# Kernel optimization log

Measured on AMD Instinct MI355X. Metric: run time of the kernel, lower is better.

## Reference

```python
import math
import jax
import jax.numpy as jnp
from jax import lax

D_MODEL = 2048
BATCH = 2
SEQ = 8192
DEPTH = 4

GRID_W = 64
CTX_LEN = 256
A_HEADS = 8
A_HEAD_DIM = 128
A_WIDTH = A_HEADS * A_HEAD_DIM
B_HEADS = 8
B_HEAD_DIM = 128
B_WIDTH = B_HEADS * B_HEAD_DIM
SHORT_CONV = 4
CHUNK = 64
RNN_WIDTH = D_MODEL
RNN_BLOCKS = 8
RNN_BLOCK = RNN_WIDTH // RNN_BLOCKS
RNN_CONV = 4
RG_C = 8.0
FFN_HIDDEN = ((8 * D_MODEL + 3 * 256 - 1) // (3 * 256)) * 256
N_EVEN = (DEPTH + 1) // 2
N_ODD = DEPTH // 2
DN_ALPHA = (2 * DEPTH) ** 0.25
DN_BETA = (8 * DEPTH) ** -0.25
EPS = 1e-6
EVEN_SPLIT_SIZES = (A_WIDTH, A_WIDTH, A_WIDTH, A_WIDTH, A_WIDTH, B_WIDTH, B_WIDTH, B_WIDTH, B_WIDTH, 2 * B_HEADS, 2 * B_HEADS)
EVEN_IN = 5 * A_WIDTH + 4 * B_WIDTH + 4 * B_HEADS


def _layer_norm(x, g, b):
    xf = x.astype(jnp.float32)
    mu = jnp.mean(xf, axis=-1, keepdims=True)
    var = jnp.mean(jnp.square(xf - mu), axis=-1, keepdims=True)
    return ((xf - mu) * lax.rsqrt(var + EPS) * g + b).astype(x.dtype)


def _rms_heads(o, w):
    of = o.astype(jnp.float32)
    of = of * lax.rsqrt(jnp.mean(jnp.square(of), axis=-1, keepdims=True) + EPS)
    return (of.reshape(o.shape[:2] + (-1,)) * w).astype(o.dtype)


def _l2norm(t):
    tf = t.astype(jnp.float32)
    return (tf * lax.rsqrt(jnp.sum(jnp.square(tf), axis=-1, keepdims=True) + EPS)).astype(t.dtype)


def _dwconv(x, w):
    k_w = w.shape[0]
    t_len = x.shape[1]
    left = k_w // 2
    xp = jnp.pad(x, ((0, 0), (left, k_w - 1 - left), (0, 0)))
    out = xp[:, 0:t_len] * w[0]
    for k in range(1, k_w):
        out = out + xp[:, k:k + t_len] * w[k]
    return out


def _split_cols(p, sizes):
    out, start = [], 0
    for s in sizes:
        out.append(p[..., start:start + s])
        start += s
    return out


def _to_chunks(t):
    bsz, t_len = t.shape[:2]
    t = t.reshape((bsz, t_len // CHUNK, CHUNK) + t.shape[2:])
    return jnp.swapaxes(jnp.moveaxis(t, 1, 0), 2, 3)


def _from_chunks(o):
    o = jnp.moveaxis(jnp.swapaxes(o, 2, 3), 0, 1)
    return o.reshape((o.shape[0], -1) + o.shape[3:])


def _hgrn2_scan(q, k, log_f, v, s0):
    dt = v.dtype
    q, k, log_f, v = (_to_chunks(t.astype(jnp.float32)) for t in (q, k, log_f, v))
    g_cum = jnp.cumsum(log_f, axis=-2)
    causal = jnp.tril(jnp.ones((CHUNK, CHUNK), dtype=bool))

    def step(s, inp):
        qc, kc, gc, vc = inp
        diff = gc[..., :, None, :] - gc[..., None, :, :]
        decay = jnp.exp(jnp.where(causal[:, :, None], diff, -jnp.inf))
        scores = jnp.einsum('bhtc,bhsc,bhtsc->bhts', qc, kc, decay)
        o = jnp.einsum('bhtc,bhcv->bhtv', qc * jnp.exp(gc), s) + jnp.einsum('bhts,bhsv->bhtv', scores, vc)
        g_last = gc[..., -1:, :]
        s = jnp.exp(g_last[..., 0, :])[..., None] * s + jnp.einsum('bhsc,bhsv->bhcv', kc * jnp.exp(g_last - gc), vc)
        return s, o

    s_final, o = lax.scan(step, s0, (q, k, g_cum, v))
    return _from_chunks(o).astype(dt), s_final


def _gdn_scan(q, k, v, g, beta, s0):
    dt = v.dtype
    dv = v.shape[-1]
    q, k, v, g, beta = (_to_chunks(t.astype(jnp.float32)) for t in (q, k, v, g, beta))
    g_cum = jnp.cumsum(g, axis=-1)
    causal = jnp.tril(jnp.ones((CHUNK, CHUNK), dtype=bool))
    strict = jnp.tril(jnp.ones((CHUNK, CHUNK), dtype=bool), -1)
    decay = jnp.exp(jnp.where(causal, g_cum[..., :, None] - g_cum[..., None, :], -jnp.inf))
    kb = k * beta[..., None]
    a_mat = jnp.where(strict, jnp.einsum('nbhtd,nbhsd->nbhts', kb, k) * decay, 0.0)
    rhs = jnp.concatenate([v * beta[..., None], kb * jnp.exp(g_cum)[..., None]], axis=-1)
    sol = lax.linalg.triangular_solve(jnp.eye(CHUNK, dtype=jnp.float32) + a_mat, rhs, left_side=True, lower=True)
    u, w = sol[..., :dv], sol[..., dv:]
    attn = jnp.einsum('nbhtd,nbhsd->nbhts', q, k) * decay

    def step(s, inp):
        qc, kc, gc, uc, wc, ac = inp
        v_new = uc - jnp.einsum('bhtc,bhcv->bhtv', wc, s)
        o = jnp.einsum('bhtc,bhcv->bhtv', qc * jnp.exp(gc)[..., None], s) + jnp.einsum('bhts,bhsv->bhtv', ac, v_new)
        g_last = gc[..., -1:]
        s = jnp.exp(g_last)[..., None] * s + jnp.einsum('bhsc,bhsv->bhcv', kc * jnp.exp(g_last - gc)[..., None], v_new)
        return s, o

    s_final, o = lax.scan(step, s0, (q, k, g_cum, u, w, attn))
    return _from_chunks(o).astype(dt), s_final


def _linear_scan(log_a, b, h0):
    dt = b.dtype
    a = jnp.exp(log_a.astype(jnp.float32))
    b = b.astype(jnp.float32)
    b = b.at[:, 0].add(a[:, 0] * h0)

    def combine(left, right):
        return left[0] * right[0], right[0] * left[1] + right[1]

    _, h = lax.associative_scan(combine, (a, b), axis=1)
    return h.astype(dt), h[:, -1]


def _bidir(scan_fn, ctx_fwd, ctx_bwd, lat_fwd, lat_bwd, s0):
    rev = lambda args: tuple(jnp.flip(t, axis=1) for t in args)
    oc_f, sc_f = scan_fn(*ctx_fwd, s0)
    ol_f, _ = scan_fn(*lat_fwd, sc_f)
    oc_b, sc_b = scan_fn(*rev(ctx_bwd), s0)
    ol_b, _ = scan_fn(*rev(lat_bwd), sc_b)
    return oc_f + jnp.flip(oc_b, axis=1), ol_f + jnp.flip(ol_b, axis=1)


def _even_prep(h, w_in, conv_w, a_log, dt_bias, lb):
    bsz, t_len = h.shape[:2]
    heads = lambda t, n: t.reshape(bsz, t_len, n, -1)
    aq, ai, af_fwd, af_bwd, ag, bq, bk, bv, bz, ba, bb = _split_cols(h @ w_in, EVEN_SPLIT_SIZES)
    a_q = heads(jax.nn.silu(aq), A_HEADS) * A_HEAD_DIM ** -0.5
    a_v = heads(ai, A_HEADS)
    hgrn = []
    for f_pre in (af_fwd, af_bwd):
        log_f = heads(jnp.log(lb + (1.0 - lb) * jax.nn.sigmoid(f_pre)), A_HEADS)
        hgrn.append((a_q, -jnp.expm1(log_f), log_f, a_v))
    qkv = jax.nn.silu(_dwconv(jnp.concatenate([bq, bk, bv], axis=-1), conv_w))
    bq, bk, bv = jnp.split(qkv, 3, axis=-1)
    b_q = _l2norm(heads(bq, B_HEADS)) * B_HEAD_DIM ** -0.5
    b_k = _l2norm(heads(bk, B_HEADS))
    b_v = heads(bv, B_HEADS)
    g = -jnp.exp(a_log) * jax.nn.softplus(ba.reshape(bsz, t_len, 2, B_HEADS) + dt_bias)
    beta = jax.nn.sigmoid(bb.reshape(bsz, t_len, 2, B_HEADS))
    gdn = [(b_q, b_k, b_v, g[:, :, d], beta[:, :, d]) for d in range(2)]
    return hgrn, gdn, ag, bz


def _even_mixer(hx, hc, w_in, conv_w, a_log, dt_bias, lb, norm_a, norm_b, w_out, need_ctx):
    bsz = hx.shape[0]
    hgrn_x, gdn_x, ag_x, bz_x = _even_prep(hx, w_in, conv_w, a_log, dt_bias, lb)
    hgrn_c, gdn_c, ag_c, bz_c = _even_prep(hc, w_in, conv_w, a_log, dt_bias, lb)
    s0_a = jnp.zeros((bsz, A_HEADS, A_HEAD_DIM, A_HEAD_DIM), jnp.float32)
    s0_b = jnp.zeros((bsz, B_HEADS, B_HEAD_DIM, B_HEAD_DIM), jnp.float32)
    oa_c, oa_x = _bidir(_hgrn2_scan, hgrn_c[0], hgrn_c[1], hgrn_x[0], hgrn_x[1], s0_a)
    ob_c, ob_x = _bidir(_gdn_scan, gdn_c[0], gdn_c[1], gdn_x[0], gdn_x[1], s0_b)

    def merge(oa, ob, ag, bz):
        ya = _rms_heads(oa, norm_a) * jax.nn.silu(ag)
        yb = _rms_heads(ob, norm_b) * jax.nn.silu(bz)
        return jnp.concatenate([ya, yb], axis=-1) @ w_out

    yx = merge(oa_x, ob_x, ag_x, bz_x)
    yc = merge(oa_c, ob_c, ag_c, bz_c) if need_ctx else None
    return yx, yc


def _odd_prep(h, w_in, conv_w, conv_b, gate_w, gate_b, lam):
    bsz, t_len = h.shape[:2]
    y_br, x_br = jnp.split(h @ w_in, 2, axis=-1)
    xc = _dwconv(x_br, conv_w) + conv_b
    gates = jnp.einsum('btnk,dgnkj->dgbtnj', xc.reshape(bsz, t_len, RNN_BLOCKS, RNN_BLOCK), gate_w)
    gates = gates.reshape(2, 2, bsz, t_len, RNN_WIDTH) + gate_b[:, :, None, None, :]
    r = jax.nn.sigmoid(gates[:, 0])
    i = jax.nn.sigmoid(gates[:, 1])
    log_a = -RG_C * r * jax.nn.softplus(-lam)[:, None, None, :]
    b = jnp.sqrt(-jnp.expm1(2.0 * log_a)) * (i * xc)
    return jax.nn.gelu(y_br), [(log_a[d], b[d]) for d in range(2)]


def _odd_mixer(hx, hc, w_in, conv_w, conv_b, gate_w, gate_b, lam, w_out, need_ctx):
    bsz, n_tok = hx.shape[:2]
    rows = n_tok // GRID_W
    hx_col = hx.reshape(bsz, rows, GRID_W, -1).transpose(0, 2, 1, 3).reshape(bsz, n_tok, -1)
    gx, dx = _odd_prep(hx_col, w_in, conv_w, conv_b, gate_w, gate_b, lam)
    gc, dc = _odd_prep(hc, w_in, conv_w, conv_b, gate_w, gate_b, lam)
    h0 = jnp.zeros((bsz, RNN_WIDTH), jnp.float32)
    rc, rx = _bidir(_linear_scan, dc[0], dc[1], dx[0], dx[1], h0)
    yx = ((gx * rx) @ w_out).reshape(bsz, GRID_W, rows, -1).transpose(0, 2, 1, 3).reshape(bsz, n_tok, -1)
    yc = (gc * rc) @ w_out if need_ctx else None
    return yx, yc


def _ffn(h, w_gu, w_down):
    gte, up = jnp.split(h @ w_gu, 2, axis=-1)
    return (jax.nn.silu(gte) * up) @ w_down


def _modulation(cond, w, b):
    return jnp.split(jax.nn.silu(cond) @ w + b, 6, axis=-1)


def setup_inputs(seed: int = 0) -> dict:
    key = jax.random.key(seed)
    ks = jax.random.split(key, 32)
    f32 = jnp.float32
    nrm = lambda i, shape, s: jax.random.normal(ks[i], shape, f32) * s
    a_log = jnp.log(jax.random.uniform(ks[20], (N_EVEN, 2, B_HEADS), f32, 1.0, 16.0))
    dt = jnp.exp(jax.random.uniform(ks[21], (N_EVEN, 2, B_HEADS), f32, math.log(1e-3), math.log(1e-1)))
    dt_bias = dt + jnp.log(-jnp.expm1(-dt))
    a_pow = jax.random.uniform(ks[22], (N_ODD, 2, RNN_WIDTH), f32, 0.9, 0.999) ** (1.0 / RG_C)
    lam = jnp.log(a_pow) - jnp.log1p(-a_pow)
# ... rest of the reference not shown
```

## Files before the change

### kernel.hip

```cpp
#include <hip/hip_runtime.h>
#include <cstdio>
#include <cstdint>
#ifndef MK_ONE_LAUNCH
#define MK_ONE_LAUNCH 1
#endif
namespace pg8 {
#define PG8_LAS __attribute__((address_space(3)))
typedef unsigned short bf16_t;
typedef short bf16x8 __attribute__((ext_vector_type(8)));
typedef float f32x4 __attribute__((ext_vector_type(4)));
typedef unsigned u32x4 __attribute__((ext_vector_type(4)));
typedef unsigned u32x2 __attribute__((ext_vector_type(2)));
constexpr int BM = 256, BK = 64, HALF = 128, HTB = HALF * BK * 2  , STAGE_BYTES = 8 * HTB, NXCD = 8, WGM = 8;
__host__ __device__ __forceinline__ int lds_byte(int r, int c) { const int st = (r >> 4) * 2 + (c >> 5), rr = r & 15, cc = c & 31, ob = rr * 64 + cc * 2; return st * 1024 + (ob ^ (((ob >> 9) & 1) << 5)); }
__host__ __device__ __forceinline__ void stage_rc(int b, int& R, int& C) { const int st = b / 1024, sb = b % 1024, swz = sb ^ (((sb >> 9) & 1) << 5); R = (st >> 1) * 16 + swz / 64; C = (st & 1) * 32 + (swz % 64) / 2; }
__host__ __device__ __forceinline__ int perm32(int rho) { const int n = rho >> 4, i = rho & 15; return 8 * (i >> 2) + 4 * n + (i & 3); }

struct Unit { int pm, pn, ka; };
struct Gemm { const bf16_t* A; const bf16_t* Bt; int M, N, K, lda, ldb; };

struct StaticOrder {
    int nM, nN, nwg, G, c;
    __host__ __device__ void init(int M, int N, int G_, int c_) { nM = M / BM; nN = N / BM; nwg = nM * nN; G = G_; c = c_; }
    __host__ __device__ bool next(int i, Unit& u) const {
// ... 513 lines not shown
    for (int i = gt; i < 4 * 3 * 12288; i += NT) { const int l = i / 36864, n = i % 12288; float s = a.in[5][l * 12288 + n];
#pragma unroll
        for (int kp = 0; kp < 8; ++kp) s += PART[(size_t)kp * 147456 + i];
        MOD[i] = s; }
    for (int i = gt; i < 2048; i += NT) { const int c = i & 1023; LB[i] = i < 1024 ? 0.f : sigm(a.in[14][1024 + c] - a.in[14][c]); }
}
__device__ __forceinline__ void store_hx(bf16* HX, int orow, const f32x4 (&v)[8], const float* sh, const float* sc, int lane) {
    unsigned long long* o8 = (unsigned long long*)(HX + (size_t)orow * D) + lane;
#pragma unroll
    for (int j = 0; j < 8; ++j) { const f32x4 s = *(const f32x4*)(sc + 4 * (lane + 64 * j)), h = *(const f32x4*)(sh + 4 * (lane + 64 * j)); const f32x4 y = v[j] * (s + 1.0f) + h;
        o8[64 * j] = (unsigned long long)pk2(y[0], y[1]) | ((unsigned long long)pk2(y[2], y[3]) << 32); }
}
__device__ __forceinline__ void ph_mod0(Frame& F, const Args& a) {
    const float* MOD = (const float*)(a.ws + WS_MOD); bf16* HX = (bf16*)(a.ws + WS_HX);
    for (int row = F.gw; row < M; row += F.NGW) {
        const float* p = row < MX ? a.in[0] + (size_t)row * D : a.in[2] + (size_t)(row - MX) * D; f32x4 v[8];
#pragma unroll
        for (int j = 0; j < 8; ++j) v[j] = *(const f32x4*)(p + 4 * (F.lane + 64 * j));
        const float* md = MOD + (size_t)mod_index(row) * 12288;
        store_hx(HX, row, v, md, md + D, F.lane);
    }
}
__device__ __forceinline__ void ph_ln(Frame& F, float* buf, int nrows, const float* g, const float* b, float* dout, bf16* HX, const float* modsh, const float* modsc, int permute) {
    for (int row = F.gw; row < nrows; row += F.NGW) {
        float* p = buf + (size_t)row * D; f32x4 v[8]; float s = 0.f;
#pragma unroll
        for (int j = 0; j < 8; ++j) { v[j] = *(const f32x4*)(p + 4 * (F.lane + 64 * j)); s += (v[j][0] + v[j][1]) + (v[j][2] + v[j][3]); }
        const float mean = wave_sum(s) * (1.f / D); float q = 0.f;
#pragma unroll
        for (int j = 0; j < 8; ++j) { v[j] = v[j] - mean; q += (v[j][0] * v[j][0] + v[j][1] * v[j][1]) + (v[j][2] * v[j][2] + v[j][3] * v[j][3]); }
        const float rstd = 1.f / sqrtf(wave_sum(q) * (1.f / D) + LN_EPS);
        float* o = dout ? dout + (size_t)row * D : p;
#pragma unroll
        for (int j = 0; j < 8; ++j) { const f32x4 gg = *(const f32x4*)(g + 4 * (F.lane + 64 * j)), bb = *(const f32x4*)(b + 4 * (F.lane + 64 * j)); v[j] = v[j] * rstd * gg + bb; *(f32x4*)(o + 4 * (F.lane + 64 * j)) = v[j]; }
        if (HX) { const int mi = mod_index(row); store_hx(HX, permute ? perm_row(row) : row, v, modsh + (size_t)mi * 12288, modsc + (size_t)mi * 12288, F.lane); }
    }
}
__device__ __forceinline__ void seg_bounds(int r, int& lo, int& hi) { if (r < MX) { lo = r & ~(SEQ - 1); hi = lo + SEQ; } else { lo = MX + ((r - MX) & ~(CTXL - 1)); hi = lo + CTXL; } }
__device__ __forceinline__ float row16_sum(float v) { v += __shfl_xor(v, 1); v += __shfl_xor(v, 2); v += __shfl_xor(v, 4); v += __shfl_xor(v, 8); return v; }
template <int MODE> __device__ __forceinline__ void ph_conv(Frame& F, const Args& a, int j) {
    constexpr int NG = MODE == 0 ? 6 : 4, LDI = MODE == 0 ? 3072 : D;
    const bf16* X = (const bf16*)(a.ws + (MODE == 0 ? WS_QKVB : WS_XBR));
    const float* cw = MODE == 0 ? a.in[11] + (size_t)j * 4 * 3072 : a.in[19] + (size_t)j * 4 * D;
    for (int it = F.gw; it < (M / 16) * NG; it += F.NGW) {
        const int si = it / NG, kg = it - si * NG, r0 = si * 16, ch = kg * 512 + 8 * F.lane;
        int lo, hi; seg_bounds(r0, lo, hi);
        float w[4][8];
#pragma unroll
        for (int k = 0; k < 4; ++k) { const f32x4 w0 = *(const f32x4*)(cw + k * LDI + ch), w1 = *(const f32x4*)(cw + k * LDI + ch + 4);
#pragma unroll
            for (int c = 0; c < 4; ++c) { w[k][c] = w0[c]; w[k][4 + c] = w1[c]; } }
        float bias[8];
#pragma unroll
        for (int c = 0; c < 8; ++c) bias[c] = 0.f;
        if (MODE == 1) { const float* cb = a.in[20] + (size_t)j * D + ch; const f32x4 b0 = *(const f32x4*)cb, b1 = *(const f32x4*)(cb + 4);
#pragma unroll
            for (int c = 0; c < 4; ++c) { bias[c] = b0[c]; bias[4 + c] = b1[c]; } }
        u32x4 xr[19];
// ... 144 lines not shown
        o += __shfl_xor(o, 16); o += __shfl_xor(o, 32);
        if (kq == 0) ob[(size_t)row * AW] = (bf16)f2bf(o);
    }
}
__device__ __forceinline__ void ph_even_scan(Frame& F, const Args& a) {
    unsigned char* ws = a.ws;
    if (F.wave == 0) { for (int wi = blockIdx.x; wi < 256; wi += F.G) hgrn_wave(wi, F.lane, (const bf16*)(ws + WS_QA), (const float*)(ws + WS_LF), (const bf16*)(ws + WS_VA), (bf16*)(ws + WS_OA)); }
    else if (F.wave == 1) { for (int wi = blockIdx.x; wi < 256; wi += F.G) gdn_wave(wi, F.lane, (const bf16*)(ws + WS_QB), (const bf16*)(ws + WS_KB), (const bf16*)(ws + WS_VB), (const float*)(ws + WS_GB), (bf16*)(ws + WS_OB)); }
}
typedef short bf16x8 __attribute__((ext_vector_type(8)));
typedef short bf16x4 __attribute__((ext_vector_type(4)));
constexpr int NCHUNK = (CTXL + SEQ) / 16;
constexpr int NCHH = 32 * NCHUNK;
constexpr int HREC = 9216;
constexpr int HQ_OFF = 0, HK_OFF = 4096, HP_OFF = 8192, HD_OFF = 8704;
constexpr int GREC = 17152;
constexpr int GW_OFF = 0, GQ_OFF = 4096, GK_OFF = 8192, GU_OFF = 12288, GAT_OFF = 16384, GAL_OFF = 16896;
__device__ __forceinline__ unsigned cvtpk(float lo, float hi) { return pg8::cvt_pk_bf16(lo, hi); }
template <int N> __device__ __forceinline__ float row_shr(float x) { return __builtin_bit_cast(float, __builtin_amdgcn_update_dpp(0, __builtin_bit_cast(int, x), 0x110 + N, 0xf, 0xf, true)); }
__device__ __forceinline__ float row_prefix(float x) { x += row_shr<1>(x); x += row_shr<2>(x); x += row_shr<4>(x); x += row_shr<8>(x); return x; }
__device__ __forceinline__ float rdlane(float x, int l) { return __builtin_bit_cast(float, __builtin_amdgcn_readlane(__builtin_bit_cast(int, x), l)); }
__device__ __forceinline__ bf16x8 mk8(unsigned a, unsigned b, unsigned c, unsigned d) { return __builtin_bit_cast(bf16x8, (u32x4){a, b, c, d}); }
__device__ __forceinline__ bf16x4 mk4(unsigned a, unsigned b) { return __builtin_bit_cast(bf16x4, (u32x2){a, b}); }
#define MFMA32(a, b, c) __builtin_amdgcn_mfma_f32_16x16x32_bf16((a), (b), (c), 0, 0, 0)
#define MFMA16(a, b, c) __builtin_amdgcn_mfma_f32_16x16x16bf16_1k((a), (b), (c), 0, 0, 0)

__device__ __forceinline__ void hgrn_s1(int chh, int lane, unsigned char* ws) {
    const int chain = chh / NCHUNK, ci = chh - chain * NCHUNK, b = chain >> 4, h = (chain >> 1) & 7, dir = chain & 1, i = lane & 15, g = lane >> 4;
    const int row = seq_row(b, dir, ci * 16 + i);
    const bf16* qrow = (const bf16*)(ws + WS_QA) + (size_t)row * AW + h * 128 + 4 * g;
    const float* frow = (const float*)(ws + WS_LF) + (size_t)dir * M * AW + (size_t)row * AW + h * 128 + 4 * g;
    unsigned char* rec = ws + WS_HREC + (size_t)chh * HREC;
    bf16* hk = (bf16*)(rec + HK_OFF) + (16 * (i >> 2)) * 4 + (i & 3);
    f32x4 pacc = {0.f, 0.f, 0.f, 0.f};
#pragma unroll
    for (int s = 0; s < 4; ++s) {
        u32x2 qv[2]; f32x4 fv[2];
#pragma unroll
        for (int hh = 0; hh < 2; ++hh) { qv[hh] = *(const u32x2*)(qrow + 32 * s + 16 * hh); fv[hh] = *(const f32x4*)(frow + 32 * s + 16 * hh); }
        float qt[8], kh[8];
#pragma unroll
        for (int hh = 0; hh < 2; ++hh) { f32x4 ddv;
#pragma unroll
            for (int j = 0; j < 4; ++j) { const int idx = 4 * hh + j; const float lf = fv[hh][j], gc = row_prefix(lf), gl = __shfl(gc, (lane & 48) | 15);
                const float eg = __expf(gc), einv = __builtin_amdgcn_rcpf(eg), f = __expf(lf), dd = __expf(gl);
                const unsigned qw = qv[hh][j >> 1]; const float q = (j & 1) ? bfhi(qw) : bflo(qw);
                qt[idx] = q * eg; kh[idx] = (1.f - f) * einv; ddv[j] = dd;
// ... 52 lines not shown
        for (int s = 0; s < t; ++s) { const float a = rdlane(Areg[t & 3], s + 16 * (t >> 2));
            xu[t][0] -= a * xu[s][0]; xu[t][1] -= a * xu[s][1]; xw[t][0] -= a * xw[s][0]; xw[t][1] -= a * xw[s][1]; }
#pragma unroll
    for (int e = 0; e < 2; ++e) { const int c = 2 * lane + e, t16 = c >> 4, m = c & 15;
        const int ks = c >> 5, slot = 4 * ((c >> 4) & 1) + (c & 3), gq = (c >> 2) & 3;
#pragma unroll
        for (int gp = 0; gp < 4; ++gp) {
            *(u32x2*)(rec + GU_OFF + ((t16 * 64 + m + 16 * gp) * 4) * 2) = (u32x2){cvtpk(xu[4 * gp][e], xu[4 * gp + 1][e]), cvtpk(xu[4 * gp + 2][e], xu[4 * gp + 3][e])};
            *(u32x2*)(rec + GK_OFF + ((t16 * 64 + m + 16 * gp) * 4) * 2) = (u32x2){cvtpk(kt[4 * gp][e], kt[4 * gp + 1][e]), cvtpk(kt[4 * gp + 2][e], kt[4 * gp + 3][e])}; }
#pragma unroll
        for (int t = 0; t < 16; ++t) *(bf16*)(rec + GW_OFF + (((ks * 64 + t + 16 * gq) * 8) + slot) * 2) = (bf16)f2bf(xw[t][e]); }
}
__device__ __forceinline__ void ph_even_s1(Frame& F, const Args& a) {
    for (int chh = F.gw; chh < NCHH; chh += F.NGW) {
#ifndef EXP_B
        hgrn_s1(chh, F.lane, a.ws);
#endif
#ifndef EXP_A
        gdn_s1(chh, F.lane, a.ws);
#endif
    }
}

#ifndef MK_TOUCH
#define MK_TOUCH 1
#endif
constexpr int PFD = 6;
__device__ __forceinline__ void touch(const unsigned char* p0, const unsigned char* p1, LAS unsigned char* scr) {
#if MK_TOUCH
    __builtin_amdgcn_global_load_lds((const unsigned*)p0, (LAS unsigned*)scr, 4, 0, 0);
    __builtin_amdgcn_global_load_lds((const unsigned*)p1, (LAS unsigned*)(scr + 256), 4, 0, 0);
#endif
}
typedef float f32x2v __attribute__((ext_vector_type(2)));
struct HSet { bf16x8 q[4]; bf16x4 p; bf16x4 v; f32x2v dpre; };
__device__ __forceinline__ void hgrn_load(HSet& R, const unsigned char* rec, const bf16* va, int row0, int stp, int lane, int g) {
#pragma unroll
    for (int s = 0; s < 4; ++s) R.q[s] = *(const bf16x8*)(rec + HQ_OFF + (s * 64 + lane) * 16);
    R.p = *(const bf16x4*)(rec + HP_OFF + lane * 8); R.dpre = *(const f32x2v*)(rec + HD_OFF + lane * 8);
#pragma unroll
    for (int j = 0; j < 4; ++j) R.v[j] = (short)va[(size_t)(row0 + stp * (4 * g + j)) * AW];
}
__device__ __forceinline__ void hgrn_s2(int chain, int vs, int lane, unsigned char* ws, LAS unsigned char* scr) {
    const int b = chain >> 4, h = (chain >> 1) & 7, dir = chain & 1, g = lane >> 4, stp = dir ? -1 : 1;
    const bf16* va = (const bf16*)(ws + WS_VA) + h * 128 + vs * 16 + (lane & 15);
    bf16* oa = (bf16*)(ws + WS_OA) + (size_t)dir * M * AW + h * 128 + vs * 16 + (lane & 15);
    const unsigned char* recs = ws + WS_HREC + (size_t)chain * NCHUNK * HREC;
    LAS unsigned char* ldsd = scr + 512;
    f32x4 S[8]; bf16x8 Sb[4];
#pragma unroll
    for (int t = 0; t < 8; ++t) S[t] = (f32x4){0.f, 0.f, 0.f, 0.f};
#pragma unroll
    for (int s = 0; s < 4; ++s) Sb[s] = mk8(0u, 0u, 0u, 0u);
    HSet A, B; u32x2 Ob[8]; bf16x4 Kc[8];
    hgrn_load(A, recs, va, seq_row(b, dir, 0), stp, lane, g);
#pragma unroll
    for (int t = 0; t < 8; ++t) Kc[t] = *(const bf16x4*)(recs + HK_OFF + (t * 64 + lane) * 8);
#define HG_TOUCH(c_) do { const int cp = min((c_) + PFD, NCHUNK - 1); const unsigned char* r_ = recs + (size_t)cp * HREC; const int rp = seq_row(b, dir, cp * 16) + stp * (lane & 15); \
        touch(r_ + lane * 128, lane < 8 ? r_ + 8192 + lane * 128 : (const unsigned char*)(va + (size_t)rp * AW), scr); } while (0)
#define HG_STEP(R, k_, cnext_) do { f32x4 O = {0.f, 0.f, 0.f, 0.f}; const unsigned char* rn_ = recs + (size_t)min((cnext_), NCHUNK - 1) * HREC; \
        *(LAS f32x2v*)(ldsd + ((k_) & 1) * 512 + lane * 8) = R.dpre; \
        _Pragma("unroll") for (int s = 0; s < 4; ++s) O = MFMA32(R.q[s], Sb[s], O); \
        O = MFMA16(R.p, R.v, O); \
        _Pragma("unroll") for (int t = 0; t < 8; ++t) { const f32x4 dv = *(const LAS f32x4*)(ldsd + ((k_) & 1) * 512 + (16 * t + 4 * g) * 4); S[t] = S[t] * dv; S[t] = MFMA16(Kc[t], R.v, S[t]); Kc[t] = *(const bf16x4*)(rn_ + HK_OFF + (t * 64 + lane) * 8); } \
        _Pragma("unroll") for (int s = 0; s < 4; ++s) Sb[s] = mk8(cvtpk(S[2 * s][0], S[2 * s][1]), cvtpk(S[2 * s][2], S[2 * s][3]), cvtpk(S[2 * s + 1][0], S[2 * s + 1][1]), cvtpk(S[2 * s + 1][2], S[2 * s + 1][3])); \
        Ob[k_] = (u32x2){cvtpk(O[0], O[1]), cvtpk(O[2], O[3])}; } while (0)
#pragma unroll 1
    for (int c8 = 0; c8 < NCHUNK; c8 += 8) {
#pragma unroll
        for (int k = 0; k < 8; k += 2) { const int ci = c8 + k;
            HG_TOUCH(ci);
            hgrn_load(B, recs + (size_t)(ci + 1) * HREC, va, seq_row(b, dir, (ci + 1) * 16), stp, lane, g);
            HG_STEP(A, k, ci + 1);
            HG_TOUCH(ci + 1);
            { const int cn = min(ci + 2, NCHUNK - 1); hgrn_load(A, recs + (size_t)cn * HREC, va, seq_row(b, dir, cn * 16), stp, lane, g); }
            HG_STEP(B, k + 1, ci + 2); }
#pragma unroll
        for (int k = 0; k < 8; ++k) { const int row0 = seq_row(b, dir, (c8 + k) * 16) + stp * 4 * g;
            oa[(size_t)row0 * AW] = (bf16)(Ob[k].x & 0xffffu); oa[(size_t)(row0 + stp) * AW] = (bf16)(Ob[k].x >> 16); oa[(size_t)(row0 + 2 * stp) * AW] = (bf16)(Ob[k].y & 0xffffu); oa[(size_t)(row0 + 3 * stp) * AW] = (bf16)(Ob[k].y >> 16); }
    }
#undef HG_STEP
#undef HG_TOUCH
}
struct GSet { bf16x8 w[4], q[4]; bf16x4 at; u32x2 u; float al; };
__device__ __forceinline__ void gdn_load(GSet& R, const unsigned char* rec, int vs, int lane) {
#pragma unroll
    for (int s = 0; s < 4; ++s) { R.w[s] = *(const bf16x8*)(rec + GW_OFF + (s * 64 + lane) * 16); R.q[s] = *(const bf16x8*)(rec + GQ_OFF + (s * 64 + lane) * 16); }
    R.at = *(const bf16x4*)(rec + GAT_OFF + lane * 8); R.u = *(const u32x2*)(rec + GU_OFF + (vs * 64 + lane) * 8); R.al = *(const float*)(rec + GAL_OFF);
}
__device__ __forceinline__ void gdn_s2(int chain, int vs, int lane, unsigned char* ws, LAS unsigned char* scr) {
    const int b = chain >> 4, h = (chain >> 1) & 7, dir = chain & 1, g = lane >> 4, stp = dir ? -1 : 1;
    bf16* ob = (bf16*)(ws + WS_OB) + (size_t)dir * M * AW + h * 128 + vs * 16 + (lane & 15);
    const unsigned char* recs = ws + WS_GREC + (size_t)chain * NCHUNK * GREC;
    f32x4 S[8]; bf16x8 Sb[4];
#pragma unroll
    for (int t = 0; t < 8; ++t) S[t] = (f32x4){0.f, 0.f, 0.f, 0.f};
#pragma unroll
    for (int s = 0; s < 4; ++s) Sb[s] = mk8(0u, 0u, 0u, 0u);
    GSet A, B; u32x2 Ob[4]; bf16x4 Kc[8];
    gdn_load(A, recs, vs, lane);
#pragma unroll
    for (int t = 0; t < 8; ++t) Kc[t] = *(const bf16x4*)(recs + GK_OFF + (t * 64 + lane) * 8);
#define GD_TOUCH(c_) do { const unsigned char* r_ = recs + (size_t)min((c_) + PFD, NCHUNK - 1) * GREC; \
        touch(r_ + lane * 128, r_ + 8192 + (lane < 32 ? lane * 128 : (lane < 36 ? 4096 + vs * 512 + (lane - 32) * 128 : 8192 + ((lane & 3) + ((lane >> 2) & 1)) * 128)), scr); } while (0)
#define GD_STEP(R, k_, cnext_) do { f32x4 WS_ = {0.f, 0.f, 0.f, 0.f}, O = {0.f, 0.f, 0.f, 0.f}; const unsigned char* rn_ = recs + (size_t)min((cnext_), NCHUNK - 1) * GREC; \
        _Pragma("unroll") for (int s = 0; s < 4; ++s) WS_ = MFMA32(R.w[s], Sb[s], WS_); \
        _Pragma("unroll") for (int s = 0; s < 4; ++s) O = MFMA32(R.q[s], Sb[s], O); \
        const bf16x4 Vn = mk4(cvtpk(bflo(R.u.x) - WS_[0], bfhi(R.u.x) - WS_[1]), cvtpk(bflo(R.u.y) - WS_[2], bfhi(R.u.y) - WS_[3])); \
        O = MFMA16(R.at, Vn, O); \
        _Pragma("unroll") for (int t = 0; t < 8; ++t) { S[t] = S[t] * R.al; S[t] = MFMA16(Kc[t], Vn, S[t]); Kc[t] = *(const bf16x4*)(rn_ + GK_OFF + (t * 64 + lane) * 8); } \
        _Pragma("unroll") for (int s = 0; s < 4; ++s) Sb[s] = mk8(cvtpk(S[2 * s][0], S[2 * s][1]), cvtpk(S[2 * s][2], S[2 * s][3]), cvtpk(S[2 * s + 1][0], S[2 * s + 1][1]), cvtpk(S[2 * s + 1][2], S[2 * s + 1][3])); \
        Ob[k_] = (u32x2){cvtpk(O[0], O[1]), cvtpk(O[2], O[3])}; } while (0)
#pragma unroll 1
    for (int c8 = 0; c8 < NCHUNK; c8 += 4) {
#pragma unroll
        for (int k = 0; k < 4; k += 2) { const int ci = c8 + k;
            GD_TOUCH(ci);
            gdn_load(B, recs + (size_t)(ci + 1) * GREC, vs, lane);
            GD_STEP(A, k, ci + 1);
            GD_TOUCH(ci + 1);
            gdn_load(A, recs + (size_t)min(ci + 2, NCHUNK - 1) * GREC, vs, lane);
            GD_STEP(B, k + 1, ci + 2); }
#pragma unroll
        for (int k = 0; k < 4; ++k) { const int row0 = seq_row(b, dir, (c8 + k) * 16) + stp * 4 * g;
            ob[(size_t)row0 * AW] = (bf16)(Ob[k].x & 0xffffu); ob[(size_t)(row0 + stp) * AW] = (bf16)(Ob[k].x >> 16); ob[(size_t)(row0 + 2 * stp) * AW] = (bf16)(Ob[k].y & 0xffffu); ob[(size_t)(row0 + 3 * stp) * AW] = (bf16)(Ob[k].y >> 16); }
    }
#undef GD_STEP
#undef GD_TOUCH
}
__device__ __forceinline__ void ph_even_s2(Frame& F, const Args& a) {
    if (F.wave >= 2) return;
    const int bx = blockIdx.x, vcu = (F.G % 8 == 0) ? (bx % 8) * (F.G / 8) + bx / 8 : bx;
    LAS unsigned char* scr = F.lds + RING_OFF + F.wave * 2048;
    for (int tp = vcu; tp < 256; tp += F.G) { const int task = 2 * tp + F.wave, mixer = task >> 8, chain = (task >> 3) & 31, vs = task & 7;
#if defined(EXP_A)
        if (mixer == 0) gdn_wave(task & 255, F.lane, (const bf16*)(a.ws + WS_QB), (const bf16*)(a.ws + WS_KB), (const bf16*)(a.ws + WS_VB), (const float*)(a.ws + WS_GB), (bf16*)(a.ws + WS_OB));
        else hgrn_s2(chain, vs, F.lane, a.ws, scr);
#elif defined(EXP_B)
        if (mixer == 0) gdn_s2(chain, vs, F.lane, a.ws, scr);
        else hgrn_wave(task & 255, F.lane, (const bf16*)(a.ws + WS_QA), (const float*)(a.ws + WS_LF), (const bf16*)(a.ws + WS_VA), (bf16*)(a.ws + WS_OA));
#else
        if (mixer == 0) gdn_s2(chain, vs, F.lane, a.ws, scr); else hgrn_s2(chain, vs, F.lane, a.ws, scr);
#endif
    }
}
constexpr int N_PHASES = 3 + 10 * DEPTH;
__host__ __device__ constexpr bool phase_used(int ph) { return true; }

__global__ void __launch_bounds__(NTHREADS, 2) fwd(Args args) {
    extern __shared__ __attribute__((aligned(16))) unsigned char lds[];
    Frame F;
    F.lds = (LAS unsigned char*)lds; F.tid = threadIdx.x; F.lane = F.tid & 63; F.wave = __builtin_amdgcn_readfirstlane(F.tid >> 6);
    F.G = gridDim.x; F.gw = F.wave * F.G + blockIdx.x; F.NGW = F.G * NWAVES;
    for (int u = F.tid; u < (LDS_BYTES - LDSCTL_OFF) / 4; u += NTHREADS) ((LAS unsigned*)(F.lds + LDSCTL_OFF))[u] = 0u;
    __syncthreads();
    const int lo = args.ph_lo, hi = args.ph_hi; const bool multi = (hi - lo) > 1;
    unsigned char* ws = args.ws;
    XcdBarrier bar; bar.bar = (unsigned*)(ws + WS_CTL) + CW_BAR; bar.x = 0; bar.st = nullptr;
    if (multi) bar = xcd_barrier_post((unsigned*)(ws + WS_CTL) + CW_BAR, (volatile LAS unsigned*)(F.lds + MISC_OFF) + 8);
#ifndef PH_SITES
#define PH_SITES 0x3ffff
#endif
#define SITE(n) ((PH_SITES >> (n)) & 1)
#ifndef PROBE_MASK
#define PROBE_MASK 0
#endif
// ... 84 lines not shown
```

Measured before the change: 10.82 ms.

## Warp-specialize even-layer scan into compute, prefetch and output-flush waves

Restructures the even-layer chunked recurrence (HGRN2 and GatedDeltaNet stage 2) so that each task gets three wave roles. A compute wave runs the MFMA scan, a toucher wave prefetches chunk records into cache via global_load_lds up to 12 chunks ahead, and a flusher wave drains outputs from an LDS ring to global memory. The roles coordinate through LDS counters. This is meant to hide load latency and remove the strided bf16 output stores from the serial critical path. It also makes layernorm process two rows per wave iteration for more memory-level parallelism, and wraps MFMA32 in an asm barrier to constrain scheduling. The cost is spin-wait synchronization, extra block-wide barriers per task, and more waves occupied per task.

New measurement: 10.40 ms. 1.04x faster.

```diff
diff --git a/kernel.hip b/kernel.hip
--- a/kernel.hip
+++ b/kernel.hip
@@ -559,18 +559,29 @@
     }
 }
 __device__ __forceinline__ void ph_ln(Frame& F, float* buf, int nrows, const float* g, const float* b, float* dout, bf16* HX, const float* modsh, const float* modsc, int permute) {
-    for (int row = F.gw; row < nrows; row += F.NGW) {
-        float* p = buf + (size_t)row * D; f32x4 v[8]; float s = 0.f;
-#pragma unroll
-        for (int j = 0; j < 8; ++j) { v[j] = *(const f32x4*)(p + 4 * (F.lane + 64 * j)); s += (v[j][0] + v[j][1]) + (v[j][2] + v[j][3]); }
-        const float mean = wave_sum(s) * (1.f / D); float q = 0.f;
-#pragma unroll
-        for (int j = 0; j < 8; ++j) { v[j] = v[j] - mean; q += (v[j][0] * v[j][0] + v[j][1] * v[j][1]) + (v[j][2] * v[j][2] + v[j][3] * v[j][3]); }
-        const float rstd = 1.f / sqrtf(wave_sum(q) * (1.f / D) + LN_EPS);
-        float* o = dout ? dout + (size_t)row * D : p;
-#pragma unroll
-        for (int j = 0; j < 8; ++j) { const f32x4 gg = *(const f32x4*)(g + 4 * (F.lane + 64 * j)), bb = *(const f32x4*)(b + 4 * (F.lane + 64 * j)); v[j] = v[j] * rstd * gg + bb; *(f32x4*)(o + 4 * (F.lane + 64 * j)) = v[j]; }
-        if (HX) { const int mi = mod_index(row); store_hx(HX, permute ? perm_row(row) : row, v, modsh + (size_t)mi * 12288, modsc + (size_t)mi * 12288, F.lane); }
+    for (int row0 = F.gw; row0 < nrows; row0 += 2 * F.NGW) {
+        f32x4 v[2][8]; float s[2] = {0.f, 0.f}, q[2] = {0.f, 0.f};
+#pragma unroll
+        for (int u = 0; u < 2; ++u) { const int row = row0 + u * F.NGW; if (row < nrows) { const float* p = buf + (size_t)row * D;
+#pragma unroll
+            for (int jj = 0; jj < 8; ++jj) v[u][jj] = *(const f32x4*)(p + 4 * (F.lane + 64 * jj)); } else {
+#pragma unroll
+            for (int jj = 0; jj < 8; ++jj) v[u][jj] = (f32x4){0.f, 0.f, 0.f, 0.f}; } }
+#pragma unroll
+        for (int u = 0; u < 2; ++u)
+#pragma unroll
+            for (int jj = 0; jj < 8; ++jj) s[u] += (v[u][jj][0] + v[u][jj][1]) + (v[u][jj][2] + v[u][jj][3]);
+#pragma unroll
+        for (int u = 0; u < 2; ++u) { const float mean = wave_sum(s[u]) * (1.f / D);
+#pragma unroll
+            for (int jj = 0; jj < 8; ++jj) { v[u][jj] = v[u][jj] - mean; q[u] += (v[u][jj][0] * v[u][jj][0] + v[u][jj][1] * v[u][jj][1]) + (v[u][jj][2] * v[u][jj][2] + v[u][jj][3] * v[u][jj][3]); } }
+#pragma unroll
+        for (int u = 0; u < 2; ++u) { const int row = row0 + u * F.NGW; if (row >= nrows) continue;
+            const float rstd = 1.f / sqrtf(wave_sum(q[u]) * (1.f / D) + LN_EPS);
+            float* o = (dout ? dout : buf) + (size_t)row * D;
+#pragma unroll
+            for (int jj = 0; jj < 8; ++jj) { const f32x4 gg = *(const f32x4*)(g + 4 * (F.lane + 64 * jj)), bb = *(const f32x4*)(b + 4 * (F.lane + 64 * jj)); v[u][jj] = v[u][jj] * rstd * gg + bb; *(f32x4*)(o + 4 * (F.lane + 64 * jj)) = v[u][jj]; }
+            if (HX) { const int mi = mod_index(row); store_hx(HX, permute ? perm_row(row) : row, v[u], modsh + (size_t)mi * 12288, modsc + (size_t)mi * 12288, F.lane); } }
     }
 }
 __device__ __forceinline__ void seg_bounds(int r, int& lo, int& hi) { if (r < MX) { lo = r & ~(SEQ - 1); hi = lo + SEQ; } else { lo = MX + ((r - MX) & ~(CTXL - 1)); hi = lo + CTXL; } }
@@ -761,7 +772,8 @@
 __device__ __forceinline__ float rdlane(float x, int l) { return __builtin_bit_cast(float, __builtin_amdgcn_readlane(__builtin_bit_cast(int, x), l)); }
 __device__ __forceinline__ bf16x8 mk8(unsigned a, unsigned b, unsigned c, unsigned d) { return __builtin_bit_cast(bf16x8, (u32x4){a, b, c, d}); }
 __device__ __forceinline__ bf16x4 mk4(unsigned a, unsigned b) { return __builtin_bit_cast(bf16x4, (u32x2){a, b}); }
-#define MFMA32(a, b, c) __builtin_amdgcn_mfma_f32_16x16x32_bf16((a), (b), (c), 0, 0, 0)
+__device__ __forceinline__ f32x4 mfma32_safe(bf16x8 a, bf16x8 b, f32x4 c) { f32x4 d = __builtin_amdgcn_mfma_f32_16x16x32_bf16(a, b, c, 0, 0, 0); asm volatile("" : "+v"(d) : "v"(a), "v"(b)); return d; }
+#define MFMA32(a, b, c) mfma32_safe((a), (b), (c))
 #define MFMA16(a, b, c) __builtin_amdgcn_mfma_f32_16x16x16bf16_1k((a), (b), (c), 0, 0, 0)
 
 __device__ __forceinline__ void hgrn_s1(int chh, int lane, unsigned char* ws) {
@@ -860,126 +872,137 @@
     }
 }
 
-#ifndef MK_TOUCH
-#define MK_TOUCH 1
-#endif
-constexpr int PFD = 6;
-__device__ __forceinline__ void touch(const unsigned char* p0, const unsigned char* p1, LAS unsigned char* scr) {
-#if MK_TOUCH
-    __builtin_amdgcn_global_load_lds((const unsigned*)p0, (LAS unsigned*)scr, 4, 0, 0);
-    __builtin_amdgcn_global_load_lds((const unsigned*)p1, (LAS unsigned*)(scr + 256), 4, 0, 0);
-#endif
-}
 typedef float f32x2v __attribute__((ext_vector_type(2)));
-struct HSet { bf16x8 q[4]; bf16x4 p; bf16x4 v; f32x2v dpre; };
-__device__ __forceinline__ void hgrn_load(HSet& R, const unsigned char* rec, const bf16* va, int row0, int stp, int lane, int g) {
-#pragma unroll
-    for (int s = 0; s < 4; ++s) R.q[s] = *(const bf16x8*)(rec + HQ_OFF + (s * 64 + lane) * 16);
-    R.p = *(const bf16x4*)(rec + HP_OFF + lane * 8); R.dpre = *(const f32x2v*)(rec + HD_OFF + lane * 8);
+constexpr int S2_NR = 4, S2_SLOT = 13824, S2_TB = 65536, S2_ORING = S2_NR * S2_SLOT, S2_CTL = S2_ORING + 4096, S2_SCR = S2_CTL + 256, PFD = 12;
+static_assert(S2_SCR + 512 + 1024 <= S2_TB && 2 * S2_TB <= RING_BYTES, "S2 LDS map");
+#define S2_SPIN(cond) do { while (cond) __builtin_amdgcn_s_sleep(1); asm volatile("" ::: "memory"); } while (0)
+#define DMA16(g, l) __builtin_amdgcn_global_load_lds((const unsigned*)(g), (LAS unsigned*)(l), 16, 0, 0)
+#define DMA4(g, l) __builtin_amdgcn_global_load_lds((const unsigned*)(g), (LAS unsigned*)(l), 4, 0, 0)
+template <int MIXER> __device__ __forceinline__ void s2_toucher(int chain, int vs, int lane, unsigned char* ws, LAS unsigned char* tb) {
+    const int b = chain >> 4, h = (chain >> 1) & 7, dir = chain & 1, stp = dir ? -1 : 1;
+    constexpr int RS = MIXER == 0 ? GREC : HREC;
+    const unsigned char* recs = ws + (MIXER == 0 ? WS_GREC : WS_HREC) + (size_t)chain * NCHUNK * RS;
+    const bf16* va = (const bf16*)(ws + WS_VA) + h * 128 + vs * 16;
+    volatile LAS unsigned* ctl = (volatile LAS unsigned*)(tb + S2_CTL);
+#pragma unroll 1
+    for (int c = 0; c < NCHUNK; ++c) {
+        S2_SPIN((int)ctl[1] + PFD < c);
+        const unsigned char* rp = recs + (size_t)c * RS;
+        if (MIXER == 0) {
+            DMA4(rp + lane * 64, tb + S2_SCR); DMA4(rp + 4096 + lane * 64, tb + S2_SCR + 256); DMA4(rp + 8192 + lane * 64, tb + S2_SCR);
+            DMA4(lane < 8 ? rp + GU_OFF + vs * 512 + lane * 64 : rp + GAT_OFF + (lane & 15) * 64, tb + S2_SCR + 256);
+        } else {
+            DMA4(rp + lane * 64, tb + S2_SCR); DMA4(rp + 4096 + lane * 64, tb + S2_SCR + 256);
+            DMA4(lane < 16 ? rp + 8192 + lane * 64 : (const unsigned char*)(va + (size_t)(seq_row(b, dir, c * 16) + stp * (lane & 15)) * AW), tb + S2_SCR);
+        }
+    }
+}
+__device__ __forceinline__ void s2_flusher(int mixer, int chain, int vs, int lane, unsigned char* ws, LAS unsigned char* tb) {
+    const int b = chain >> 4, h = (chain >> 1) & 7, dir = chain & 1, stp = dir ? -1 : 1, t = lane >> 2, vq = lane & 3;
+    bf16* o = (bf16*)(ws + (mixer == 0 ? WS_OB : WS_OA)) + (size_t)dir * M * AW + h * 128 + vs * 16 + 4 * vq;
+    volatile LAS unsigned* ctl = (volatile LAS unsigned*)(tb + S2_CTL);
+#pragma unroll 1
+    for (int c = 0; c < NCHUNK; ++c) {
+        S2_SPIN((int)ctl[2] <= c);
+        const LAS unsigned short* sl = (const LAS unsigned short*)(tb + S2_ORING + (c & 7) * 512) + t;
+        const unsigned a0 = sl[(4 * vq + 0) * 16], a1 = sl[(4 * vq + 1) * 16], a2 = sl[(4 * vq + 2) * 16], a3 = sl[(4 * vq + 3) * 16];
+        *(u32x2*)(o + (size_t)(seq_row(b, dir, c * 16) + stp * t) * AW) = (u32x2){a0 | (a1 << 16), a2 | (a3 << 16)};
+        asm volatile("s_waitcnt lgkmcnt(0)" ::: "memory");
+        if (lane == 0) ctl[3] = (unsigned)(c + 1);
+    }
+}
+#define S2_PUBLISH_O(c_, Ov, fl_) do { if ((int)(fl_) < (c_) - 7) S2_SPIN((int)ctl[3] < (c_) - 7); \
+        *(LAS u32x2*)(tb + S2_ORING + ((c_) & 7) * 512 + (lane & 15) * 32 + g * 8) = (u32x2){cvtpk((Ov)[0], (Ov)[1]), cvtpk((Ov)[2], (Ov)[3])}; \
+        asm volatile("" ::: "memory"); if (lane == 0) ctl[2] = (unsigned)((c_) + 1); } while (0)
+#define S2_PACK_SB() do { _Pragma("unroll") for (int s = 0; s < 4; ++s) Sb[s] = mk8(cvtpk(S[2 * s][0], S[2 * s][1]), cvtpk(S[2 * s][2], S[2 * s][3]), cvtpk(S[2 * s + 1][0], S[2 * s + 1][1]), cvtpk(S[2 * s + 1][2], S[2 * s + 1][3])); } while (0)
+struct HSet { bf16x8 q[4]; bf16x4 k[8]; bf16x4 p; bf16x4 v; f32x2v dpre; };
+__device__ __forceinline__ void hgrn_ld(HSet& R, const unsigned char* rec, const bf16* va, int row0, int stp, int lane, int g) {
+    const unsigned l16 = (unsigned)lane * 16u, l8 = (unsigned)lane * 8u;
+#pragma unroll
+    for (int s = 0; s < 4; ++s) R.q[s] = *(const bf16x8*)(rec + HQ_OFF + s * 1024 + l16);
+#pragma unroll
+    for (int t = 0; t < 8; ++t) R.k[t] = *(const bf16x4*)(rec + HK_OFF + t * 512 + l8);
+    R.p = *(const bf16x4*)(rec + HP_OFF + l8); R.dpre = *(const f32x2v*)(rec + HD_OFF + l8);
 #pragma unroll
     for (int j = 0; j < 4; ++j) R.v[j] = (short)va[(size_t)(row0 + stp * (4 * g + j)) * AW];
 }
-__device__ __forceinline__ void hgrn_s2(int chain, int vs, int lane, unsigned char* ws, LAS unsigned char* scr) {
+__device__ __forceinline__ void hgrn_s2c(int chain, int vs, int lane, unsigned char* ws, LAS unsigned char* tb) {
     const int b = chain >> 4, h = (chain >> 1) & 7, dir = chain & 1, g = lane >> 4, stp = dir ? -1 : 1;
     const bf16* va = (const bf16*)(ws + WS_VA) + h * 128 + vs * 16 + (lane & 15);
-    bf16* oa = (bf16*)(ws + WS_OA) + (size_t)dir * M * AW + h * 128 + vs * 16 + (lane & 15);
     const unsigned char* recs = ws + WS_HREC + (size_t)chain * NCHUNK * HREC;
-    LAS unsigned char* ldsd = scr + 512;
+    volatile LAS unsigned* ctl = (volatile LAS unsigned*)(tb + S2_CTL);
     f32x4 S[8]; bf16x8 Sb[4];
 #pragma unroll
     for (int t = 0; t < 8; ++t) S[t] = (f32x4){0.f, 0.f, 0.f, 0.f};
 #pragma unroll
     for (int s = 0; s < 4; ++s) Sb[s] = mk8(0u, 0u, 0u, 0u);
-    HSet A, B; u32x2 Ob[8]; bf16x4 Kc[8];
-    hgrn_load(A, recs, va, seq_row(b, dir, 0), stp, lane, g);
-#pragma unroll
-    for (int t = 0; t < 8; ++t) Kc[t] = *(const bf16x4*)(recs + HK_OFF + (t * 64 + lane) * 8);
-#define HG_TOUCH(c_) do { const int cp = min((c_) + PFD, NCHUNK - 1); const unsigned char* r_ = recs + (size_t)cp * HREC; const int rp = seq_row(b, dir, cp * 16) + stp * (lane & 15); \
-        touch(r_ + lane * 128, lane < 8 ? r_ + 8192 + lane * 128 : (const unsigned char*)(va + (size_t)rp * AW), scr); } while (0)
-#define HG_STEP(R, k_, cnext_) do { f32x4 O = {0.f, 0.f, 0.f, 0.f}; const unsigned char* rn_ = recs + (size_t)min((cnext_), NCHUNK - 1) * HREC; \
-        *(LAS f32x2v*)(ldsd + ((k_) & 1) * 512 + lane * 8) = R.dpre; \
+    HSet A, B;
+    hgrn_ld(A, recs, va, seq_row(b, dir, 0), stp, lane, g);
+#define HG_STEP(R, Rn, c_) do { const int cn_ = min((c_) + 1, NCHUNK - 1); \
+        LAS unsigned char* ld_ = tb + S2_SCR + 512 + ((c_) & 1) * 512; \
+        *(LAS f32x2v*)(ld_ + lane * 8) = R.dpre; const unsigned fl_ = ctl[3]; \
+        f32x4 dv[8]; _Pragma("unroll") for (int t = 0; t < 8; ++t) dv[t] = *(const LAS f32x4*)(ld_ + (16 * t + 4 * g) * 4); \
+        __builtin_amdgcn_s_waitcnt(0x0F70); \
+        hgrn_ld(Rn, recs + (size_t)cn_ * HREC, va, seq_row(b, dir, cn_ * 16), stp, lane, g); \
+        f32x4 O = {0.f, 0.f, 0.f, 0.f}; \
         _Pragma("unroll") for (int s = 0; s < 4; ++s) O = MFMA32(R.q[s], Sb[s], O); \
+        _Pragma("unroll") for (int t = 0; t < 8; ++t) S[t] = S[t] * dv[t]; \
         O = MFMA16(R.p, R.v, O); \
-        _Pragma("unroll") for (int t = 0; t < 8; ++t) { const f32x4 dv = *(const LAS f32x4*)(ldsd + ((k_) & 1) * 512 + (16 * t + 4 * g) * 4); S[t] = S[t] * dv; S[t] = MFMA16(Kc[t], R.v, S[t]); Kc[t] = *(const bf16x4*)(rn_ + HK_OFF + (t * 64 + lane) * 8); } \
-        _Pragma("unroll") for (int s = 0; s < 4; ++s) Sb[s] = mk8(cvtpk(S[2 * s][0], S[2 * s][1]), cvtpk(S[2 * s][2], S[2 * s][3]), cvtpk(S[2 * s + 1][0], S[2 * s + 1][1]), cvtpk(S[2 * s + 1][2], S[2 * s + 1][3])); \
-        Ob[k_] = (u32x2){cvtpk(O[0], O[1]), cvtpk(O[2], O[3])}; } while (0)
+        _Pragma("unroll") for (int t = 0; t < 8; ++t) S[t] = MFMA16(R.k[t], R.v, S[t]); \
+        if (lane == 0) ctl[1] = (unsigned)((c_) + 1); \
+        S2_PACK_SB(); S2_PUBLISH_O(c_, O, fl_); } while (0)
 #pragma unroll 1
-    for (int c8 = 0; c8 < NCHUNK; c8 += 8) {
-#pragma unroll
-        for (int k = 0; k < 8; k += 2) { const int ci = c8 + k;
-            HG_TOUCH(ci);
-            hgrn_load(B, recs + (size_t)(ci + 1) * HREC, va, seq_row(b, dir, (ci + 1) * 16), stp, lane, g);
-            HG_STEP(A, k, ci + 1);
-            HG_TOUCH(ci + 1);
-            { const int cn = min(ci + 2, NCHUNK - 1); hgrn_load(A, recs + (size_t)cn * HREC, va, seq_row(b, dir, cn * 16), stp, lane, g); }
-            HG_STEP(B, k + 1, ci + 2); }
-#pragma unroll
-        for (int k = 0; k < 8; ++k) { const int row0 = seq_row(b, dir, (c8 + k) * 16) + stp * 4 * g;
-            oa[(size_t)row0 * AW] = (bf16)(Ob[k].x & 0xffffu); oa[(size_t)(row0 + stp) * AW] = (bf16)(Ob[k].x >> 16); oa[(size_t)(row0 + 2 * stp) * AW] = (bf16)(Ob[k].y & 0xffffu); oa[(size_t)(row0 + 3 * stp) * AW] = (bf16)(Ob[k].y >> 16); }
-    }
+    for (int c = 0; c < NCHUNK; c += 2) { HG_STEP(A, B, c); HG_STEP(B, A, c + 1); }
 #undef HG_STEP
-#undef HG_TOUCH
-}
-struct GSet { bf16x8 w[4], q[4]; bf16x4 at; u32x2 u; float al; };
-__device__ __forceinline__ void gdn_load(GSet& R, const unsigned char* rec, int vs, int lane) {
-#pragma unroll
-    for (int s = 0; s < 4; ++s) { R.w[s] = *(const bf16x8*)(rec + GW_OFF + (s * 64 + lane) * 16); R.q[s] = *(const bf16x8*)(rec + GQ_OFF + (s * 64 + lane) * 16); }
-    R.at = *(const bf16x4*)(rec + GAT_OFF + lane * 8); R.u = *(const u32x2*)(rec + GU_OFF + (vs * 64 + lane) * 8); R.al = *(const float*)(rec + GAL_OFF);
-}
-__device__ __forceinline__ void gdn_s2(int chain, int vs, int lane, unsigned char* ws, LAS unsigned char* scr) {
-    const int b = chain >> 4, h = (chain >> 1) & 7, dir = chain & 1, g = lane >> 4, stp = dir ? -1 : 1;
-    bf16* ob = (bf16*)(ws + WS_OB) + (size_t)dir * M * AW + h * 128 + vs * 16 + (lane & 15);
+}
+struct GSet { bf16x8 w[4], q[4]; bf16x4 k[8]; bf16x4 at; u32x2 u; float al; };
+__device__ __forceinline__ void gdn_ld(GSet& R, const unsigned char* rec, int vs, int lane) {
+    const unsigned l16 = (unsigned)lane * 16u, l8 = (unsigned)lane * 8u;
+#pragma unroll
+    for (int s = 0; s < 4; ++s) { R.w[s] = *(const bf16x8*)(rec + GW_OFF + s * 1024 + l16); R.q[s] = *(const bf16x8*)(rec + GQ_OFF + s * 1024 + l16); }
+#pragma unroll
+    for (int t = 0; t < 8; ++t) R.k[t] = *(const bf16x4*)(rec + GK_OFF + t * 512 + l8);
+    R.at = *(const bf16x4*)(rec + GAT_OFF + l8); R.u = *(const u32x2*)(rec + GU_OFF + vs * 512 + l8); R.al = *(const float*)(rec + GAL_OFF);
+}
+__device__ __forceinline__ void gdn_s2c(int chain, int vs, int lane, unsigned char* ws, LAS unsigned char* tb) {
+    const int g = lane >> 4;
     const unsigned char* recs = ws + WS_GREC + (size_t)chain * NCHUNK * GREC;
+    volatile LAS unsigned* ctl = (volatile LAS unsigned*)(tb + S2_CTL);
     f32x4 S[8]; bf16x8 Sb[4];
 #pragma unroll
     for (int t = 0; t < 8; ++t) S[t] = (f32x4){0.f, 0.f, 0.f, 0.f};
 #pragma unroll
     for (int s = 0; s < 4; ++s) Sb[s] = mk8(0u, 0u, 0u, 0u);
-    GSet A, B; u32x2 Ob[4]; bf16x4 Kc[8];
-    gdn_load(A, recs, vs, lane);
-#pragma unroll
-    for (int t = 0; t < 8; ++t) Kc[t] = *(const bf16x4*)(recs + GK_OFF + (t * 64 + lane) * 8);
-#define GD_TOUCH(c_) do { const unsigned char* r_ = recs + (size_t)min((c_) + PFD, NCHUNK - 1) * GREC; \
-        touch(r_ + lane * 128, r_ + 8192 + (lane < 32 ? lane * 128 : (lane < 36 ? 4096 + vs * 512 + (lane - 32) * 128 : 8192 + ((lane & 3) + ((lane >> 2) & 1)) * 128)), scr); } while (0)
-#define GD_STEP(R, k_, cnext_) do { f32x4 WS_ = {0.f, 0.f, 0.f, 0.f}, O = {0.f, 0.f, 0.f, 0.f}; const unsigned char* rn_ = recs + (size_t)min((cnext_), NCHUNK - 1) * GREC; \
+    GSet A, B;
+    gdn_ld(A, recs, vs, lane);
+#define GD_STEP(R, Rn, c_) do { const int cn_ = min((c_) + 1, NCHUNK - 1); const unsigned fl_ = ctl[3]; \
+        __builtin_amdgcn_s_waitcnt(0x0F70);        \
+        gdn_ld(Rn, recs + (size_t)cn_ * GREC, vs, lane); \
+        f32x4 WS_ = {0.f, 0.f, 0.f, 0.f}, O = {0.f, 0.f, 0.f, 0.f}; \
         _Pragma("unroll") for (int s = 0; s < 4; ++s) WS_ = MFMA32(R.w[s], Sb[s], WS_); \
         _Pragma("unroll") for (int s = 0; s < 4; ++s) O = MFMA32(R.q[s], Sb[s], O); \
+        _Pragma("unroll") for (int t = 0; t < 8; ++t) S[t] = S[t] * R.al; \
         const bf16x4 Vn = mk4(cvtpk(bflo(R.u.x) - WS_[0], bfhi(R.u.x) - WS_[1]), cvtpk(bflo(R.u.y) - WS_[2], bfhi(R.u.y) - WS_[3])); \
         O = MFMA16(R.at, Vn, O); \
-        _Pragma("unroll") for (int t = 0; t < 8; ++t) { S[t] = S[t] * R.al; S[t] = MFMA16(Kc[t], Vn, S[t]); Kc[t] = *(const bf16x4*)(rn_ + GK_OFF + (t * 64 + lane) * 8); } \
-        _Pragma("unroll") for (int s = 0; s < 4; ++s) Sb[s] = mk8(cvtpk(S[2 * s][0], S[2 * s][1]), cvtpk(S[2 * s][2], S[2 * s][3]), cvtpk(S[2 * s + 1][0], S[2 * s + 1][1]), cvtpk(S[2 * s + 1][2], S[2 * s + 1][3])); \
-        Ob[k_] = (u32x2){cvtpk(O[0], O[1]), cvtpk(O[2], O[3])}; } while (0)
+        _Pragma("unroll") for (int t = 0; t < 8; ++t) S[t] = MFMA16(R.k[t], Vn, S[t]); \
+        if (lane == 0) ctl[1] = (unsigned)((c_) + 1); \
+        S2_PACK_SB(); S2_PUBLISH_O(c_, O, fl_); } while (0)
 #pragma unroll 1
-    for (int c8 = 0; c8 < NCHUNK; c8 += 4) {
-#pragma unroll
-        for (int k = 0; k < 4; k += 2) { const int ci = c8 + k;
-            GD_TOUCH(ci);
-            gdn_load(B, recs + (size_t)(ci + 1) * GREC, vs, lane);
-            GD_STEP(A, k, ci + 1);
-            GD_TOUCH(ci + 1);
-            gdn_load(A, recs + (size_t)min(ci + 2, NCHUNK - 1) * GREC, vs, lane);
-            GD_STEP(B, k + 1, ci + 2); }
-#pragma unroll
-        for (int k = 0; k < 4; ++k) { const int row0 = seq_row(b, dir, (c8 + k) * 16) + stp * 4 * g;
-            ob[(size_t)row0 * AW] = (bf16)(Ob[k].x & 0xffffu); ob[(size_t)(row0 + stp) * AW] = (bf16)(Ob[k].x >> 16); ob[(size_t)(row0 + 2 * stp) * AW] = (bf16)(Ob[k].y & 0xffffu); ob[(size_t)(row0 + 3 * stp) * AW] = (bf16)(Ob[k].y >> 16); }
-    }
+    for (int c = 0; c < NCHUNK; c += 2) { GD_STEP(A, B, c); GD_STEP(B, A, c + 1); }
 #undef GD_STEP
-#undef GD_TOUCH
 }
 __device__ __forceinline__ void ph_even_s2(Frame& F, const Args& a) {
-    if (F.wave >= 2) return;
     const int bx = blockIdx.x, vcu = (F.G % 8 == 0) ? (bx % 8) * (F.G / 8) + bx / 8 : bx;
-    LAS unsigned char* scr = F.lds + RING_OFF + F.wave * 2048;
-    for (int tp = vcu; tp < 256; tp += F.G) { const int task = 2 * tp + F.wave, mixer = task >> 8, chain = (task >> 3) & 31, vs = task & 7;
-#if defined(EXP_A)
-        if (mixer == 0) gdn_wave(task & 255, F.lane, (const bf16*)(a.ws + WS_QB), (const bf16*)(a.ws + WS_KB), (const bf16*)(a.ws + WS_VB), (const float*)(a.ws + WS_GB), (bf16*)(a.ws + WS_OB));
-        else hgrn_s2(chain, vs, F.lane, a.ws, scr);
-#elif defined(EXP_B)
-        if (mixer == 0) gdn_s2(chain, vs, F.lane, a.ws, scr);
-        else hgrn_wave(task & 255, F.lane, (const bf16*)(a.ws + WS_QA), (const float*)(a.ws + WS_LF), (const bf16*)(a.ws + WS_VA), (bf16*)(a.ws + WS_OA));
-#else
-        if (mixer == 0) gdn_s2(chain, vs, F.lane, a.ws, scr); else hgrn_s2(chain, vs, F.lane, a.ws, scr);
-#endif
+    const int role = F.wave >> 1, ts = F.wave & 1;
+    LAS unsigned char* tb = F.lds + RING_OFF + ts * S2_TB;
+    for (int tp = vcu; tp < 256; tp += F.G) {
+        if (F.tid < 128) ((LAS unsigned*)(F.lds + RING_OFF + (F.tid >> 6) * S2_TB + S2_CTL))[F.tid & 63] = 0u;
+        __syncthreads();
+        const int task = 2 * tp + ts, mixer = task >> 8, chain = (task >> 3) & 31, vs = task & 7;
+        if (role == 0) { if (mixer == 0) gdn_s2c(chain, vs, F.lane, a.ws, tb); else hgrn_s2c(chain, vs, F.lane, a.ws, tb); }
+        else if (role == 1) { if (mixer == 0) s2_toucher<0>(chain, vs, F.lane, a.ws, tb); else s2_toucher<1>(chain, vs, F.lane, a.ws, tb); }
+        else if (role == 2) s2_flusher(mixer, chain, vs, F.lane, a.ws, tb);
+        __syncthreads();
     }
 }
 constexpr int N_PHASES = 3 + 10 * DEPTH;
```
